# Kernel tuning notes

Hardware: AMD Instinct MI355X
Metric: run time of the kernel (lower is better)

Reference implementation:

```python
"""Hybrid decoder trunk: Griffin RG-LRU layers followed by stick-breaking attention layers that share one YOCO-style K/V.

Inputs: x (BATCH, SEQ, D_MODEL) float32 plus learned parameters (see setup_inputs).
Output: (BATCH, SEQ, D_MODEL).

Per layer (macaron): x += 1/2 SwiGLU(RMSNorm(x)); x += Mixer(RMSNorm(x)); x += 1/2 SwiGLU(RMSNorm(x)).
Layers 0..N_A-1 use the Griffin recurrent block (GeLU gate branch x [conv4 -> RG-LRU] branch).
The residual stream after the last RG-LRU layer is normed and projected ONCE to keys/values
(per-head RMS-normed keys) that every later stick-breaking layer attends to with its own queries.
"""
import jax, jax.numpy as jnp
from jax import lax

D_MODEL = 1024
BATCH = 4
SEQ = 4096
DEPTH = 2

N_A = DEPTH // 2
N_B = DEPTH - N_A
D_FF = 2816
LRU_WIDTH = D_MODEL
LRU_BLOCKS = 4
LRU_BW = LRU_WIDTH // LRU_BLOCKS
CONV_W = 4
LRU_C = 8.0
N_HEADS = 16
HEAD_DIM = 64
D_ATTN = N_HEADS * HEAD_DIM
Q_BLOCK = 128
EPS = 1e-6


def rms_norm(x, gain):
    xf = x.astype(jnp.float32)
    y = xf * lax.rsqrt(jnp.mean(xf * xf, axis=-1, keepdims=True) + EPS)
    return (y * gain.astype(jnp.float32)).astype(x.dtype)


def swiglu(h, w13, w2):
    gate, up = jnp.split(h @ w13, 2, axis=-1)
    return (jax.nn.silu(gate) * up) @ w2


def causal_depthwise_conv(x, w, b):
    S = x.shape[1]
    xp = jnp.pad(x, ((0, 0), (CONV_W - 1, 0), (0, 0)))
    y = b
    for k in range(CONV_W):
        y = y + w[k] * xp[:, k:k + S]
    return y


def block_diag_linear(x, w, b):
    Bt, S, _ = x.shape
    xb = x.reshape(Bt, S, LRU_BLOCKS, LRU_BW)
    y = jnp.einsum('bsnc,ncd->bsnd', xb, w).reshape(Bt, S, LRU_WIDTH)
    return y + b


def linear_recurrence(a, u):
    def step(h, au):
        a_t, u_t = au
        h = a_t * h + u_t
        return h, h
    h0 = jnp.zeros((a.shape[0], a.shape[2]), jnp.float32)
    _, hs = lax.scan(step, h0, (jnp.swapaxes(a, 0, 1), jnp.swapaxes(u, 0, 1)))
    return jnp.swapaxes(hs, 0, 1)


def rglru_block(h, w_in, conv_w, conv_b, w_r, b_r, w_i, b_i, lam, w_out):
    gate_br, rec = jnp.split(h @ w_in, 2, axis=-1)
    gate_br = jax.nn.gelu(gate_br)
    xc = causal_depthwise_conv(rec, conv_w, conv_b)
    r = jax.nn.sigmoid(block_diag_linear(xc, w_r, b_r))
    i = jax.nn.sigmoid(block_diag_linear(xc, w_i, b_i))
    log_a = -LRU_C * r.astype(jnp.float32) * jax.nn.softplus(-lam.astype(jnp.float32))
    a = jnp.exp(log_a)
    mult = jnp.sqrt(-jnp.expm1(2.0 * log_a))
    u = mult * (i * xc).astype(jnp.float32)
    hs = linear_recurrence(a, u)
    y = hs.astype(h.dtype) * gate_br
    return y @ w_out


def heads(t):
    Bt, S, _ = t.shape
    return t.reshape(Bt, S, N_HEADS, HEAD_DIM).transpose(0, 2, 1, 3)


def shared_kv(x, kv_gain, w_kv, k_gain):
    hkv = rms_norm(x, kv_gain)
    k, v = jnp.split(hkv @ w_kv, 2, axis=-1)
    k = rms_norm(heads(k), k_gain)
    return k, heads(v)


def stick_breaking_attention(q, k, v):
    S = q.shape[2]
    scale = HEAD_DIM ** -0.5
    outs = []
    for blk in range(S // Q_BLOCK):
        q0 = blk * Q_BLOCK
        end = q0 + Q_BLOCK
        z = jnp.einsum('bhqd,bhkd->bhqk', q[:, :, q0:end], k[:, :, :end]).astype(jnp.float32) * scale
        t_pos = q0 + jnp.arange(Q_BLOCK)[:, None]
        s_pos = jnp.arange(end)[None, :]
        mask = s_pos < t_pos
        log_stay = jnp.where(mask, -jax.nn.softplus(z), 0.0)
        stay_after = lax.cumsum(log_stay, axis=3, reverse=True) - log_stay
        log_w = jax.nn.log_sigmoid(z) + stay_after
        w = jnp.where(mask, jnp.exp(log_w), 0.0)
        o = jnp.einsum('bhqk,bhkd->bhqd', w, v[:, :, :end].astype(jnp.float32))
        outs.append(o.astype(v.dtype))
    return jnp.concatenate(outs, axis=2)


def stick_breaking_block(h, k, v, w_q, q_gain, w_o):
    q = rms_norm(heads(h @ w_q), q_gain)
    o = stick_breaking_attention(q, k, v)
    Bt, _, S, _ = o.shape
    o = o.transpose(0, 2, 1, 3).reshape(Bt, S, D_ATTN)
    return o @ w_o


def setup_inputs(seed: int = 0) -> dict:
    key = jax.random.key(seed)
    keys = jax.random.split(key, 32)
    counter = [0]
    f32 = jnp.float32

    def nk():
        k = keys[counter[0]]
        counter[0] += 1
        return k

    def w(shape, fan_in, scale=1.0):
        return jax.random.normal(nk(), shape, f32) * (scale * fan_in ** -0.5)

    def gain(shape):
        return 1.0 + 0.02 * jax.random.normal(nk(), shape, f32)

    def bias(shape):
        return 0.02 * jax.random.normal(nk(), shape, f32)

    a0 = jax.random.uniform(nk(), (N_A, LRU_WIDTH), f32, 0.9, 0.999)
    return {
        "x": jax.random.normal(nk(), (BATCH, SEQ, D_MODEL), f32),
        "ffn1_norm": gain((DEPTH, D_MODEL)),
        "ffn1_w13": w((DEPTH, D_MODEL, 2 * D_FF), D_MODEL),
        "ffn1_w2": w((DEPTH, D_FF, D_MODEL), D_FF, 0.5),
        "mix_norm": gain((DEPTH, D_MODEL)),
        "a_w_in": w((N_A, D_MODEL, 2 * LRU_WIDTH), D_MODEL),
        "a_conv_w": w((N_A, CONV_W, LRU_WIDTH), CONV_W),
        "a_conv_b": bias((N_A, LRU_WIDTH)),
        "a_w_r": w((N_A, LRU_BLOCKS, LRU_BW, LRU_BW), LRU_BW),
        "a_b_r": bias((N_A, LRU_WIDTH)),
        "a_w_i": w((N_A, LRU_BLOCKS, LRU_BW, LRU_BW), LRU_BW),
        "a_b_i": bias((N_A, LRU_WIDTH)),
        "a_lambda": jnp.log(a0) - jnp.log1p(-a0),
        "a_w_out": w((N_A, LRU_WIDTH, D_MODEL), LRU_WIDTH),
        "kv_norm": gain((D_MODEL,)),
        "w_kv": w((D_MODEL, 2 * D_ATTN), D_MODEL),
        "k_norm": gain((HEAD_DIM,)),
        "b_w_q": w((N_B, D_MODEL, D_ATTN), D_MODEL),
        "q_norm": gain((N_B, HEAD_DIM)),
        "b_w_o": w((N_B, D_ATTN, D_MODEL), D_ATTN),
        "ffn2_norm": gain((DEPTH, D_MODEL)),
        "ffn2_w13": w((DEPTH, D_MODEL, 2 * D_FF), D_MODEL),
        "ffn2_w2": w((DEPTH, D_FF, D_MODEL), D_FF, 0.5),
    }


def reference(x, ffn1_norm, ffn1_w13, ffn1_w2, mix_norm, a_w_in, a_conv_w, a_conv_b,
              a_w_r, a_b_r, a_w_i, a_b_i, a_lambda, a_w_out, kv_norm, w_kv, k_norm,
              b_w_q, q_norm, b_w_o, ffn2_norm, ffn2_w13, ffn2_w2):
    k_shared = None
    v_shared = None
    for l in range(DEPTH):
        if l == N_A:
            k_shared, v_shared = shared_kv(x, kv_norm, w_kv, k_norm)
        x = x + 0.5 * swiglu(rms_norm(x, ffn1_norm[l]), ffn1_w13[l], ffn1_w2[l])
        h = rms_norm(x, mix_norm[l])
        if l < N_A:
            x = x + rglru_block(h, a_w_in[l], a_conv_w[l], a_conv_b[l], a_w_r[l], a_b_r[l],
                                a_w_i[l], a_b_i[l], a_lambda[l], a_w_out[l])
        else:
            j = l - N_A
            x = x + stick_breaking_block(h, k_shared, v_shared, b_w_q[j], q_norm[j], b_w_o[j])
        x = x + 0.5 * swiglu(rms_norm(x, ffn2_norm[l]), ffn2_w13[l], ffn2_w2[l])
    return x
```

## Files before the change

### kernel.hip

```cpp
#include <hip/hip_runtime.h>
#include <hip/hip_cooperative_groups.h>
#include <cstdio>
#include <cstdint>
#include <cmath>
namespace cg = cooperative_groups;

#ifndef MK_COOP
#define MK_COOP 1
#endif

#define LAS __attribute__((address_space(3)))
typedef unsigned short bf16_t;
typedef short bf16x8 __attribute__((ext_vector_type(8)));
typedef float f32x4 __attribute__((ext_vector_type(4)));
typedef float f32x2 __attribute__((ext_vector_type(2)));
typedef float f32x16 __attribute__((ext_vector_type(16)));
typedef unsigned u32x4 __attribute__((ext_vector_type(4)));
typedef unsigned u32x2 __attribute__((ext_vector_type(2)));

constexpr int BATCH = 4, SEQ = 4096, D = 1024, FF = 2816, NH = 16, HD = 64;
constexpr int M = BATCH * SEQ;
constexpr float EPS = 1e-6f;
constexpr float LOG2E = 1.4426950408889634f, LN2 = 0.6931471805599453f;

// ... 38 lines not shown
struct Unit { int pm, pn; };
struct Gemm { const bf16_t* A; const bf16_t* Bt; int M, N, K, lda, adiv; };

struct StaticOrder {
    int nM, nN, nwg, G, c;
    __device__ void init(int M_, int N_, int G_, int c_) { nM = M_ / BM; nN = N_ / BM; nwg = nM * nN; G = G_; c = c_; }
    __device__ bool next(int i, Unit& u) const {
        const long L = (long)i * G + c; if (L >= nwg) return false;
        int wgid = (int)L; { const int q = nwg / NXCD, r = nwg % NXCD, xcd = wgid % NXCD, off = wgid / NXCD; wgid = (xcd < r ? xcd * (q + 1) : r * (q + 1) + (xcd - r) * q) + off; }
        const int nig = WGM * nN, gid = wgid / nig, fm = gid * WGM, gsz = (nM - fm) < WGM ? (nM - fm) : WGM;
        u.pm = fm + ((wgid % nig) % gsz); u.pn = (wgid % nig) / gsz; return true;
    }
};

template <class Epi, bool ALIGN_EPI>
__device__ __forceinline__ void gemm_phase(LAS unsigned char* lds, const Gemm g, const StaticOrder& S, const Epi& E) {
    const int tid = threadIdx.x, wid = __builtin_amdgcn_readfirstlane(tid >> 6), lane = tid & 63, wr = wid >> 2, wc = wid & 3, fr = lane & 15, fq = lane >> 4;
    const int K = g.K, nt = K / BK, lda = g.lda;
    unsigned voffA[2], voffB[2];
#pragma unroll
    for (int i = 0; i < 2; ++i) { int R, C; stage_rc(tid * 16 + i * 8192, R, C); const int Rb = (R & ~31) + perm32(R & 31);
        voffA[i] = (unsigned)(R * lda + C) * 2u; voffB[i] = (unsigned)(Rb * K + C) * 2u; }
    const size_t kstep = (size_t)(BK * 2);
    const size_t hA = (size_t)HALF * lda * 2, hB = (size_t)HALF * K * 2;
    const size_t tA = 2 * hA, tB = 2 * hB;
    const unsigned ldsw = (unsigned)wid * 1024u;
    const int aoff = lds_byte(wr * 64 + fr, fq * 8), boff = lds_byte(wc * 32 + fr, fq * 8);
#define PG8_SA(b, h) (((b) * 2 + (h)) * HTB)
#define PG8_SB(b, h) ((4 + (b) * 2 + (h)) * HTB)
#define PG8_STAGE(bufoff, gbase, voff) do { _Pragma("unroll") for (int _i = 0; _i < 2; ++_i) \
        __builtin_amdgcn_global_load_lds((const unsigned*)((const char*)(gbase) + (voff)[_i]), (LAS unsigned*)(lds + (bufoff) + ldsw + _i * 8192), 16, 0, 0); } while (0)
#define PG8_LDA(dst, b, h) do { _Pragma("unroll") for (int m = 0; m < 4; ++m) _Pragma("unroll") for (int k = 0; k < 2; ++k) dst[m][k] = *(const LAS bf16x8*)(lds + PG8_SA(b, h) + aoff + m * 2048 + k * 1024); } while (0)
#define PG8_LDB(dst, b, h) do { _Pragma("unroll") for (int n = 0; n < 2; ++n) _Pragma("unroll") for (int k = 0; k < 2; ++k) dst[n][k] = *(const LAS bf16x8*)(lds + PG8_SB(b, h) + boff + n * 2048 + k * 1024); } while (0)
#define PG8_MMA(ai, bj, At, Bt) do { __builtin_amdgcn_s_setprio(1); _Pragma("unroll") for (int m = 0; m < 4; ++m) _Pragma("unroll") for (int n = 0; n < 2; ++n) _Pragma("unroll") for (int k = 0; k < 2; ++k) \
        acc[ai][bj][m][n] = __builtin_amdgcn_mfma_f32_16x16x32_bf16(Bt[n][k], At[m][k], acc[ai][bj][m][n], 0, 0, 0); __builtin_amdgcn_s_setprio(0); } while (0)
#define PG8_WAIT_V(n) asm volatile("s_waitcnt vmcnt(" #n ")" ::: "memory")
#define PG8_WAIT_L(n) asm volatile("s_waitcnt lgkmcnt(" #n ")" ::: "memory")
#define PG8_BAR __builtin_amdgcn_s_barrier()
#define PG8_SCHED __builtin_amdgcn_sched_barrier(0)
#define PG8_ABASE(u) ((const char*)g.A + (size_t)(u).pm * tA + (g.adiv ? (size_t)((u).pn / g.adiv) * K * 2 : (size_t)0))
#define PG8_BBASE(u) ((const char*)g.Bt + (size_t)(u).pn * tB)
    Unit cur, nxt; int ui = 0;
    if (!S.next(0, cur)) return;
    f32x4 acc[2][2][4][2];
#pragma unroll
    for (int a = 0; a < 2; ++a)
#pragma unroll
        for (int b = 0; b < 2; ++b)
#pragma unroll
            for (int m = 0; m < 4; ++m)
#pragma unroll
                for (int n = 0; n < 2; ++n) acc[a][b][m][n] = (f32x4){0.f, 0.f, 0.f, 0.f};
    bf16x8 At[4][2], B0[2][2], B1[2][2];
    const char* cA = PG8_ABASE(cur); const char* cB = PG8_BBASE(cur);
    PG8_STAGE(PG8_SB(0, 0), cB, voffB); PG8_STAGE(PG8_SB(0, 1), cB + hB, voffB); PG8_STAGE(PG8_SA(0, 0), cA, voffA); PG8_STAGE(PG8_SA(0, 1), cA + hA, voffA);
    if (wr == 1) PG8_BAR;
    PG8_WAIT_V(2); PG8_BAR;
    PG8_STAGE(PG8_SB(1, 0), cB + kstep, voffB); PG8_STAGE(PG8_SA(1, 0), cA + kstep, voffA); PG8_STAGE(PG8_SB(1, 1), cB + hB + kstep, voffB);
    PG8_WAIT_V(6); PG8_BAR;
    for (;;) {
        const bool has_next = S.next(ui + 1, nxt);
        const char* nA = has_next ? PG8_ABASE(nxt) : cA; const char* nB = has_next ? PG8_BBASE(nxt) : cB;
#pragma unroll 1
        for (int t = 0; t < nt; t += 2) {
            const bool last = (t == nt - 2);
            const char* a1 = cA + (size_t)(t + 1) * kstep;
            const char* a2 = last ? nA : cA + (size_t)(t + 2) * kstep; const char* b2 = last ? nB : cB + (size_t)(t + 2) * kstep;
            const char* a3 = a2 + kstep; const char* b3 = b2 + kstep;
            PG8_LDB(B0, 0, 0); PG8_LDB(B1, 0, 1); PG8_SCHED; PG8_LDA(At, 0, 0); PG8_STAGE(PG8_SA(1, 1), a1 + hA, voffA);
            PG8_WAIT_V(8); PG8_WAIT_L(0); PG8_BAR; PG8_MMA(0, 0, At, B0); PG8_MMA(0, 1, At, B1); PG8_BAR; PG8_SCHED;
            PG8_LDA(At, 0, 1); PG8_STAGE(PG8_SB(0, 0), b2, voffB); PG8_STAGE(PG8_SB(0, 1), b2 + hB, voffB); PG8_STAGE(PG8_SA(0, 0), a2, voffA);
            PG8_WAIT_V(8); PG8_WAIT_L(0); PG8_BAR; PG8_MMA(1, 0, At, B0); PG8_MMA(1, 1, At, B1); PG8_BAR; PG8_SCHED;
            PG8_LDB(B0, 1, 0); PG8_LDB(B1, 1, 1); PG8_SCHED; PG8_LDA(At, 1, 0); PG8_STAGE(PG8_SA(0, 1), a2 + hA, voffA);
            PG8_WAIT_V(8); PG8_WAIT_L(0); PG8_BAR; PG8_MMA(0, 0, At, B0); PG8_MMA(0, 1, At, B1); PG8_BAR; PG8_SCHED;
            PG8_LDA(At, 1, 1); PG8_STAGE(PG8_SB(1, 0), b3, voffB); PG8_STAGE(PG8_SB(1, 1), b3 + hB, voffB); PG8_STAGE(PG8_SA(1, 0), a3, voffA);
            PG8_WAIT_V(8); PG8_WAIT_L(0); PG8_BAR; PG8_MMA(1, 0, At, B0); PG8_MMA(1, 1, At, B1); PG8_BAR; PG8_SCHED;
        }
        if constexpr (ALIGN_EPI) { if (wr == 0) PG8_BAR; }
        E(acc, cur, wr, wc, fr, fq);
        if (!has_next) break;
#pragma unroll
        for (int a = 0; a < 2; ++a)
#pragma unroll
            for (int b = 0; b < 2; ++b)
#pragma unroll
                for (int m = 0; m < 4; ++m)
#pragma unroll
                    for (int n = 0; n < 2; ++n) acc[a][b][m][n] = (f32x4){0.f, 0.f, 0.f, 0.f};
        cur = nxt; cA = nA; cB = nB; ++ui;
        if constexpr (ALIGN_EPI) { if (wr == 1) PG8_BAR; }
    }
    PG8_WAIT_V(0);
    if constexpr (!ALIGN_EPI) { if (wr == 0) PG8_BAR; }
    PG8_BAR;
#undef PG8_SA
#undef PG8_SB
#undef PG8_STAGE
#undef PG8_LDA
#undef PG8_LDB
#undef PG8_MMA
#undef PG8_WAIT_V
#undef PG8_WAIT_L
#undef PG8_BAR
#undef PG8_SCHED
#undef PG8_ABASE
#undef PG8_BBASE
}

typedef f32x4 Acc[2][2][4][2];
__device__ __forceinline__ float rstd_of(const float* ss, int row) { return 1.0f / sqrtf(ss[row] * (1.0f / D) + EPS); }

__device__ __forceinline__ void rstd8(const float* ss, int rbase, float (&rs)[2][4]) {
    float t[2][4];
#pragma unroll
    for (int ai = 0; ai < 2; ++ai)
#pragma unroll
        for (int m = 0; m < 4; ++m) t[ai][m] = ss[rbase + ai * HALF + m * 16];
#pragma unroll
    for (int ai = 0; ai < 2; ++ai)
#pragma unroll
        for (int m = 0; m < 4; ++m) rs[ai][m] = 1.0f / sqrtf(t[ai][m] * (1.0f / D) + EPS);
}
__device__ __forceinline__ void epi_swiglu(const Acc& acc, int pm, int pnf, int wr, int wc, int fr, int fq, const float* ss, bf16_t* act) {
    const int col = pnf * 128 + wc * 32 + 8 * fq;
    float rs8[2][4]; rstd8(ss, pm * BM + wr * 64 + fr, rs8);
#pragma unroll
    for (int ai = 0; ai < 2; ++ai)
#pragma unroll
        for (int m = 0; m < 4; ++m) {
            const int row = pm * BM + ai * HALF + wr * 64 + m * 16 + fr; const float rs = rs8[ai][m];
            float o[8];
#pragma unroll
            for (int n = 0; n < 2; ++n)
#pragma unroll
                for (int j = 0; j < 4; ++j) { const float gt = acc[ai][0][m][n][j] * rs, up = acc[ai][1][m][n][j] * rs; o[n * 4 + j] = gt * sigm(gt) * up; }
            u32x4 w; w.x = cvt_pk_bf16(o[0], o[1]); w.y = cvt_pk_bf16(o[2], o[3]); w.z = cvt_pk_bf16(o[4], o[5]); w.w = cvt_pk_bf16(o[6], o[7]);
            __builtin_nontemporal_store(w, (u32x4*)(act + (size_t)row * FF + col));
        }
}
struct EpiSwiglu { const float* ss; bf16_t* act;
    __device__ __forceinline__ void operator()(const Acc& acc, const Unit& u, int wr, int wc, int fr, int fq) const { epi_swiglu(acc, u.pm, u.pn, wr, wc, fr, fq, ss, act); } };

template <bool IN_F32, bool FINAL> struct EpiResid { const float* xin; float* xout; bf16_t* xb; float* ssn; float alpha;
    __device__ __forceinline__ void operator()(const Acc& acc, const Unit& u, int wr, int wc, int fr, int fq) const {
        const size_t cbase = (size_t)u.pn * BM + wc * 32 + 8 * fq;
#pragma unroll
        for (int ai = 0; ai < 2; ++ai) {
            f32x4 xr[4][2][2];
#pragma unroll
            for (int m = 0; m < 4; ++m)
#pragma unroll
                for (int bj = 0; bj < 2; ++bj) {
                    const size_t off = (size_t)(u.pm * BM + ai * HALF + wr * 64 + m * 16 + fr) * D + cbase + bj * HALF;
                    if (IN_F32) { xr[m][bj][0] = *(const f32x4*)(xin + off); xr[m][bj][1] = *(const f32x4*)(xin + off + 4); }
                    else { const u32x4 xw = *(const u32x4*)(xb + off); xr[m][bj][0] = __builtin_bit_cast(f32x4, xw); }
                }
#pragma unroll
            for (int m = 0; m < 4; ++m) {
                const int row = u.pm * BM + ai * HALF + wr * 64 + m * 16 + fr; float sq = 0.f;
#pragma unroll
                for (int bj = 0; bj < 2; ++bj) {
                    const size_t off = (size_t)row * D + cbase + bj * HALF;
                    f32x4 x0, x1;
                    if (IN_F32) { x0 = xr[m][bj][0]; x1 = xr[m][bj][1]; }
                    else { const u32x4 xw = __builtin_bit_cast(u32x4, xr[m][bj][0]); x0 = (f32x4){bf_lo(xw.x), bf_hi(xw.x), bf_lo(xw.y), bf_hi(xw.y)}; x1 = (f32x4){bf_lo(xw.z), bf_hi(xw.z), bf_lo(xw.w), bf_hi(xw.w)}; }
                    const f32x4 y0 = x0 + acc[ai][bj][m][0] * alpha, y1 = x1 + acc[ai][bj][m][1] * alpha;
                    if (FINAL) { *(f32x4*)(xout + off) = y0; *(f32x4*)(xout + off + 4) = y1; }
                    else {
                        sq += (y0[0] * y0[0] + y0[1] * y0[1]) + (y0[2] * y0[2] + y0[3] * y0[3]) + (y1[0] * y1[0] + y1[1] * y1[1]) + (y1[2] * y1[2] + y1[3] * y1[3]);
                        u32x4 w; w.x = cvt_pk_bf16(y0[0], y0[1]); w.y = cvt_pk_bf16(y0[2], y0[3]); w.z = cvt_pk_bf16(y1[0], y1[1]); w.w = cvt_pk_bf16(y1[2], y1[3]);
                        *(u32x4*)(xb + off) = w;
                    }
                }
                if (!FINAL) { sq += __shfl_xor(sq, 16); sq += __shfl_xor(sq, 32); if (fq == 0) atomicAdd(ssn + row, sq); }
            }
        }
    } };
typedef EpiResid<true, false> EpiResidIn; typedef EpiResid<false, false> EpiResidMid; typedef EpiResid<false, true> EpiResidOut;

struct EpiWin { const float* ss; bf16_t* gb; bf16_t* rec;
    __device__ __forceinline__ void operator()(const Acc& acc, const Unit& u, int wr, int wc, int fr, int fq) const {
        const bool isg = u.pn < 4; const int ct = (u.pn & 3) * BM;
        float rs8[2][4]; rstd8(ss, u.pm * BM + wr * 64 + fr, rs8);
#pragma unroll
        for (int ai = 0; ai < 2; ++ai)
#pragma unroll
            for (int m = 0; m < 4; ++m) {
                const int row = u.pm * BM + ai * HALF + wr * 64 + m * 16 + fr; const float rs = rs8[ai][m];
#pragma unroll
                for (int bj = 0; bj < 2; ++bj) {
                    const size_t off = (size_t)row * D + ct + bj * HALF + wc * 32 + 8 * fq;
                    const f32x4 v0 = acc[ai][bj][m][0] * rs, v1 = acc[ai][bj][m][1] * rs;
                    if (isg) { u32x4 w; w.x = cvt_pk_bf16(gelu_tanh(v0[0]), gelu_tanh(v0[1])); w.y = cvt_pk_bf16(gelu_tanh(v0[2]), gelu_tanh(v0[3]));
                        w.z = cvt_pk_bf16(gelu_tanh(v1[0]), gelu_tanh(v1[1])); w.w = cvt_pk_bf16(gelu_tanh(v1[2]), gelu_tanh(v1[3])); *(u32x4*)(gb + off) = w; }
                    else { u32x4 w; w.x = cvt_pk_bf16(v0[0], v0[1]); w.y = cvt_pk_bf16(v0[2], v0[3]); w.z = cvt_pk_bf16(v1[0], v1[1]); w.w = cvt_pk_bf16(v1[2], v1[3]); *(u32x4*)(rec + off) = w; }
                }
            }
    } };

struct EpiGate { const bf16_t* xc; const float* b_r; const float* b_i; const float* sp8; bf16_t* aout; bf16_t* uout;
    __device__ __forceinline__ void operator()(const Acc& acc, const Unit& u, int wr, int wc, int fr, int fq) const {
        const int ch = u.pn * 128 + wc * 32 + 8 * fq;
        float br[8], bi[8], sp[8];
#pragma unroll
        for (int n = 0; n < 2; ++n) { const f32x4 a_ = *(const f32x4*)(b_r + ch + 4 * n), b_ = *(const f32x4*)(b_i + ch + 4 * n), c_ = *(const f32x4*)(sp8 + ch + 4 * n);
#pragma unroll
            for (int j = 0; j < 4; ++j) { br[4 * n + j] = a_[j]; bi[4 * n + j] = b_[j]; sp[4 * n + j] = c_[j]; } }
        u32x4 xcw[2][4];
#pragma unroll
        for (int ai = 0; ai < 2; ++ai)
#pragma unroll
            for (int m = 0; m < 4; ++m) xcw[ai][m] = *(const u32x4*)(xc + (size_t)(u.pm * BM + ai * HALF + wr * 64 + m * 16 + fr) * D + ch);
#pragma unroll
        for (int ai = 0; ai < 2; ++ai)
#pragma unroll
            for (int m = 0; m < 4; ++m) {
                const int row = u.pm * BM + ai * HALF + wr * 64 + m * 16 + fr; const size_t off = (size_t)row * D + ch;
                const u32x4 xw = xcw[ai][m];
                const float xv[8] = {bf_lo(xw.x), bf_hi(xw.x), bf_lo(xw.y), bf_hi(xw.y), bf_lo(xw.z), bf_hi(xw.z), bf_lo(xw.w), bf_hi(xw.w)};
                float av[8], uv[8];
#pragma unroll
                for (int j = 0; j < 8; ++j) {
                    const float r = sigm(acc[ai][0][m][j >> 2][j & 3] + br[j]), ig = sigm(acc[ai][1][m][j >> 2][j & 3] + bi[j]);
                    const float la2 = r * sp[j];
                    const float a = __builtin_amdgcn_exp2f(la2);
                    av[j] = la2; uv[j] = __builtin_amdgcn_sqrtf(fmaxf(1.0f - a * a, 0.f)) * ig * xv[j];
                }
                u32x4 wa; wa.x = cvt_pk_bf16(av[0], av[1]); wa.y = cvt_pk_bf16(av[2], av[3]); wa.z = cvt_pk_bf16(av[4], av[5]); wa.w = cvt_pk_bf16(av[6], av[7]);
                *(u32x4*)(aout + off) = wa;
                u32x4 w; w.x = cvt_pk_bf16(uv[0], uv[1]); w.y = cvt_pk_bf16(uv[2], uv[3]); w.z = cvt_pk_bf16(uv[4], uv[5]); w.w = cvt_pk_bf16(uv[6], uv[7]);
                *(u32x4*)(uout + off) = w;
            }
    } };

__device__ __forceinline__ void epi_headnorm(const Acc& acc, int pm, int pnh, int wr, int wc, int fr, int fq, const float* ss, const float* gain, float oscale, bf16_t* out) {
    const int head = 4 * pnh + wc;
    float sc[2][4]; rstd8(ss, pm * BM + wr * 64 + fr, sc);
#pragma unroll
    for (int ai = 0; ai < 2; ++ai)
#pragma unroll
        for (int m = 0; m < 4; ++m) {
            const float rs = sc[ai][m];
            float sq = 0.f;
#pragma unroll
            for (int bj = 0; bj < 2; ++bj)
#pragma unroll
                for (int n = 0; n < 2; ++n) { const f32x4 v = acc[ai][bj][m][n]; sq += (v[0] * v[0] + v[1] * v[1]) + (v[2] * v[2] + v[3] * v[3]); }
            sq += __shfl_xor(sq, 16); sq += __shfl_xor(sq, 32);
            sc[ai][m] = rs * oscale / sqrtf(sq * rs * rs * (1.0f / HD) + EPS);
        }
#pragma unroll
    for (int bj = 0; bj < 2; ++bj) {
        const f32x4 g0 = *(const f32x4*)(gain + 32 * bj + 8 * fq), g1 = *(const f32x4*)(gain + 32 * bj + 8 * fq + 4);
#pragma unroll
        for (int ai = 0; ai < 2; ++ai)
#pragma unroll
            for (int m = 0; m < 4; ++m) {
                const int row = pm * BM + ai * HALF + wr * 64 + m * 16 + fr;
                const f32x4 v0 = acc[ai][bj][m][0] * g0 * sc[ai][m], v1 = acc[ai][bj][m][1] * g1 * sc[ai][m];
                u32x4 w; w.x = cvt_pk_bf16(v0[0], v0[1]); w.y = cvt_pk_bf16(v0[2], v0[3]); w.z = cvt_pk_bf16(v1[0], v1[1]); w.w = cvt_pk_bf16(v1[2], v1[3]);
                *(u32x4*)(out + (size_t)row * D + head * HD + 32 * bj + 8 * fq) = w;
                asm volatile("" ::: "memory");
            }
    }
}
struct EpiQ { const float* ss; const float* gain; bf16_t* q;
    __device__ __forceinline__ void operator()(const Acc& acc, const Unit& u, int wr, int wc, int fr, int fq) const { epi_headnorm(acc, u.pm, u.pn, wr, wc, fr, fq, ss, gain, 0.125f * LOG2E, q); } };
struct EpiKvSwiglu { const float* ss; const float* kgain; bf16_t* kout; bf16_t* vt; bf16_t* act;
    __device__ __forceinline__ void operator()(const Acc& acc, const Unit& u, int wr, int wc, int fr, int fq) const {
        if (u.pn >= 8) { epi_swiglu(acc, u.pm, u.pn - 8, wr, wc, fr, fq, ss, act); return; }
        if (u.pn < 4) { epi_headnorm(acc, u.pm, u.pn, wr, wc, fr, fq, ss, kgain, 1.0f, kout); return; }
        const int head = 4 * (u.pn - 4) + wc;
        float rs8[2][4]; rstd8(ss, u.pm * BM + wr * 64 + fr, rs8);
        const int row0 = u.pm * BM + wr * 64 + fr, b = row0 / SEQ, s0 = row0 % SEQ;
        bf16_t* base = vt + ((size_t)(b * NH + head) * HD + 8 * fq) * SEQ + s0;
#pragma unroll
        for (int bj = 0; bj < 2; ++bj)
#pragma unroll
            for (int j = 0; j < 8; ++j) {
                bf16_t* p = base + (size_t)(32 * bj + j) * SEQ;
#pragma unroll
                for (int ai = 0; ai < 2; ++ai)
#pragma unroll
                    for (int m = 0; m < 4; ++m) p[ai * HALF + m * 16] = (bf16_t)(cvt_pk_bf16(acc[ai][bj][m][j >> 2][j & 3] * rs8[ai][m], 0.f) & 0xffffu);
                asm volatile("" ::: "memory");
            }
    } };
}


#define XB_TMO      128
#define XB_XCNT(j)  (256  + 64 * (j))
#define XB_XSUB(j)  (1280 + 64 * (j))
#define XB_XGEN(j)  (2304 + 64 * (j))
#define XB_TOP      3328
#define XB_TOPGEN   3392
#define XCD_BAR_WORDS 3456
#define XB_SPIN_CAP (1u << 18)
__device__ __forceinline__ unsigned xb_ld(unsigned* p)              { return __hip_atomic_load(p, __ATOMIC_RELAXED, __HIP_MEMORY_SCOPE_AGENT); }
__device__ __forceinline__ unsigned xb_add(unsigned* p, unsigned v) { return __hip_atomic_fetch_add(p, v, __ATOMIC_RELAXED, __HIP_MEMORY_SCOPE_AGENT); }
__device__ __forceinline__ unsigned xb_xcc_id() { return (unsigned)__builtin_amdgcn_s_getreg((3 << 11) | 20) & 0xFu; }
#define XB_SPIN(cond, bar) do { unsigned _sp = 0; while (cond) { __builtin_amdgcn_s_sleep(1); \
    if ((++_sp & 255u) == 0u) { if (xb_ld(&(bar)[XB_TMO])) break; if (_sp > XB_SPIN_CAP) { atomicAdd(&(bar)[XB_TMO], 1u); break; } } } } while (0)
struct XcdBarrier { unsigned* bar; unsigned x; volatile LAS unsigned* st; };
__device__ __forceinline__ XcdBarrier xcd_barrier_post(unsigned* bar, volatile LAS unsigned* st) {
    XcdBarrier b; b.bar = bar; b.x = xb_xcc_id(); b.st = st;
    if (threadIdx.x == 0) (void)xb_add(&bar[XB_XCNT(b.x)], 1u);
    return b;
}
__device__ __forceinline__ void xcd_barrier_complete(unsigned* bar, unsigned x, unsigned& nloc, unsigned& nx) {
    const unsigned G = gridDim.x * gridDim.y * gridDim.z;
    unsigned sum, cnt, mine, sp = 0u;
    for (;;) {
        sum = 0u; cnt = 0u; mine = 0u;
#pragma unroll
        for (unsigned j = 0; j < 16; ++j) { const unsigned c = xb_ld(&bar[XB_XCNT(j)]); sum += c; cnt += (c > 0u) ? 1u : 0u; mine = (j == x) ? c : mine; }
        if (sum == G) break;
        __builtin_amdgcn_s_sleep(1);
        if ((++sp & 255u) == 0u) { if (xb_ld(&bar[XB_TMO])) break; if (sp > XB_SPIN_CAP) { atomicAdd(&bar[XB_TMO], 1u); break; } }
    }
    nloc = mine > 0u ? mine : 1u; nx = cnt > 0u ? cnt : 1u;
}
__device__ __forceinline__ void xcd_barrier(const XcdBarrier& b) {
    asm volatile("s_waitcnt vmcnt(0)" ::: "memory");
    __syncthreads();
    if (threadIdx.x == 0) {
// ... 166 lines not shown
#pragma unroll
            for (int e = 0; e < 8; ++e) h = pp[e] * h + hh[e];
        }
        for (; j < ck; ++j) h = pc[(b0 + j) * 256 + cgp] * h + hl[(b0 + j) * 256 + cgp];
#pragma unroll 8
        for (int t = 0; t < SC_L; ++t) { const size_t off = (row0 + t) * D + 4 * cgp; const u32x2 aw = *(const u32x2*)(av + off); const f32x4 aa = {__builtin_amdgcn_exp2f(bf_lo(aw.x)), __builtin_amdgcn_exp2f(bf_hi(aw.x)), __builtin_amdgcn_exp2f(bf_lo(aw.y)), __builtin_amdgcn_exp2f(bf_hi(aw.y))}; const u32x2 uw = *(const u32x2*)(uv + off);
            const f32x4 uu = {bf_lo(uw.x), bf_hi(uw.x), bf_lo(uw.y), bf_hi(uw.y)}; h = aa * h + uu;
            const u32x2 gw = *(const u32x2*)(gb + off); u32x2 o; o.x = cvt_pk_bf16(h[0] * bf_lo(gw.x), h[1] * bf_hi(gw.x)); o.y = cvt_pk_bf16(h[2] * bf_lo(gw.y), h[3] * bf_hi(gw.y));
            *(u32x2*)(yb + off) = o; }
    }
}

constexpr float SB_TINY = 5.42e-20f;
struct SbFrag { bf16x8 kf[4]; bf16x8 vf[2][2]; };
constexpr int ATT_KSTR = 1088, ATT_VOFF = 4 * ATT_KSTR, ATT_SLOT = ATT_VOFF + 4096, WAVE_LDS = 2 * ATT_SLOT;
__device__ __forceinline__ void sb_dma(LAS unsigned char* slot, const bf16_t* kg, const bf16_t* vg, int k0) {
    const bf16_t* k = kg + (size_t)k0 * D; const bf16_t* v = vg + k0;
#define SB_GLDS(g, o) __builtin_amdgcn_global_load_lds((const unsigned*)(g), (LAS unsigned*)(slot + (o)), 16, 0, 0)
    SB_GLDS(k, 0); SB_GLDS(k + 8 * D, ATT_KSTR); SB_GLDS(k + 16 * D, 2 * ATT_KSTR); SB_GLDS(k + 24 * D, 3 * ATT_KSTR);
    SB_GLDS(v, ATT_VOFF); SB_GLDS(v + (size_t)16 * SEQ, ATT_VOFF + 1024); SB_GLDS(v + (size_t)32 * SEQ, ATT_VOFF + 2048); SB_GLDS(v + (size_t)48 * SEQ, ATT_VOFF + 3072);
#undef SB_GLDS
}
template <int N> __device__ __forceinline__ void sb_wait() { asm volatile("s_waitcnt vmcnt(%0)" :: "n"(N) : "memory"); }
struct SbAddr { int k[4]; int v[4]; };
__device__ __forceinline__ void sb_read(SbFrag& f, const LAS unsigned char* slot, const SbAddr& ad) {
#pragma unroll
    for (int d0 = 0; d0 < 4; ++d0) f.kf[d0] = *(const LAS bf16x8*)(slot + ad.k[d0]);
#pragma unroll
    for (int dh = 0; dh < 2; ++dh)
#pragma unroll
        for (int mm = 0; mm < 2; ++mm) f.vf[dh][mm] = *(const LAS bf16x8*)(slot + ad.v[dh * 2 + mm]);
}
template <bool DIAG> __device__ __forceinline__ void sb_tile(const SbFrag& f, const bf16x8 (&qf)[4], f32x16& o0, f32x16& o1, float& carry, int lim, int hi) {
    f32x16 s;
#pragma unroll
    for (int r = 0; r < 16; ++r) s[r] = 0.f;
#pragma unroll
    for (int d0 = 0; d0 < 4; ++d0) s = __builtin_amdgcn_mfma_f32_32x32x16_bf16(f.kf[d0], qf[d0], s, 0, 0, 0);
    float wv[16]; float run = 1.f;
#pragma unroll
    for (int r = 15; r >= 0; --r) {
        float stay = __builtin_amdgcn_rcpf(1.0f + __builtin_amdgcn_exp2f(s[r]));
        float beta = 1.0f - stay;
        if (DIAG) { const bool ok = r < lim; stay = ok ? stay : 1.0f; beta = ok ? beta : 0.f; }
        wv[r] = beta * run; run *= stay;
    }
    const float other = __shfl_xor(run, 32);
    const float base = carry * (hi == 0 ? other : 1.0f);
    carry *= run * other;
    u32x4 p0, p1;
    p0.x = cvt_pk_bf16(wv[0] * base, wv[1] * base); p0.y = cvt_pk_bf16(wv[2] * base, wv[3] * base); p0.z = cvt_pk_bf16(wv[4] * base, wv[5] * base); p0.w = cvt_pk_bf16(wv[6] * base, wv[7] * base);
    p1.x = cvt_pk_bf16(wv[8] * base, wv[9] * base); p1.y = cvt_pk_bf16(wv[10] * base, wv[11] * base); p1.z = cvt_pk_bf16(wv[12] * base, wv[13] * base); p1.w = cvt_pk_bf16(wv[14] * base, wv[15] * base);
    const bf16x8 pa0 = __builtin_bit_cast(bf16x8, p0), pa1 = __builtin_bit_cast(bf16x8, p1);
    o0 = __builtin_amdgcn_mfma_f32_32x32x16_bf16(f.vf[0][0], pa0, o0, 0, 0, 0); o0 = __builtin_amdgcn_mfma_f32_32x32x16_bf16(f.vf[0][1], pa1, o0, 0, 0, 0);
    o1 = __builtin_amdgcn_mfma_f32_32x32x16_bf16(f.vf[1][0], pa0, o1, 0, 0, 0); o1 = __builtin_amdgcn_mfma_f32_32x32x16_bf16(f.vf[1][1], pa1, o1, 0, 0, 0);
}
__device__ __forceinline__ void sb_unit(const bf16_t* Q, const bf16_t* K, const bf16_t* VT, bf16_t* O, int b, int h, int qb, int lane, LAS unsigned char* slotA, LAS unsigned char* slotB, const SbAddr& ad) {
    const int j = lane & 31, hi = lane >> 5, q0 = qb * 32; const size_t rowbase = (size_t)b * SEQ;
    const bf16_t* qp = Q + (rowbase + q0 + j) * D + h * HD + 8 * hi;
    bf16x8 qf[4];
#pragma unroll
    for (int d0 = 0; d0 < 4; ++d0) qf[d0] = *(const bf16x8*)(qp + 16 * d0);
    const int k8w = lane >> 3, cw = (lane & 7) ^ k8w, aw = lane >> 4, d16w = 4 * ((lane >> 2) & 3) + aw, pw = (lane & 3) ^ aw;
    const bf16_t* kg = K + (rowbase + k8w) * D + h * HD + 8 * cw;
    const bf16_t* vg = VT + ((size_t)(b * NH + h) * HD + d16w) * SEQ + 8 * pw;
    f32x16 o0, o1;
#pragma unroll
    for (int r = 0; r < 16; ++r) { o0[r] = 0.f; o1[r] = 0.f; }
    float carry = 1.f;
    SbFrag f;
    sb_dma(slotA, kg, vg, q0);
    sb_dma(slotB, kg, vg, qb > 0 ? q0 - 32 : 0);
    sb_wait<8>(); sb_read(f, slotA, ad);
    sb_tile<true>(f, qf, o0, o1, carry, j - 16 * hi, hi);
    for (int kt = qb - 1; kt >= 0; kt -= 2) {
        sb_dma(slotA, kg, vg, (kt > 0 ? kt - 1 : 0) * 32);
        sb_wait<8>(); sb_read(f, slotB, ad);
        sb_tile<false>(f, qf, o0, o1, carry, 64, hi);
        if (kt == 0 || __all(carry < SB_TINY)) break;
        sb_dma(slotB, kg, vg, (kt > 1 ? kt - 2 : 0) * 32);
        sb_wait<8>(); sb_read(f, slotA, ad);
        sb_tile<false>(f, qf, o0, o1, carry, 64, hi);
        if (__all(carry < SB_TINY)) break;
    }
    sb_wait<0>();
    unsigned char* orow = (unsigned char*)(O + (rowbase + q0 + j) * D + h * HD) + (hi ? 16 : 0);
#pragma unroll
    for (int k = 0; k < 8; k += 2) {
        const int g = k & 3;
        u32x2 a, bq;
        if (k < 4) { a.x = cvt_pk_bf16(o0[4 * g], o0[4 * g + 1]); a.y = cvt_pk_bf16(o0[4 * g + 2], o0[4 * g + 3]); bq.x = cvt_pk_bf16(o0[4 * g + 4], o0[4 * g + 5]); bq.y = cvt_pk_bf16(o0[4 * g + 6], o0[4 * g + 7]); }
        else       { a.x = cvt_pk_bf16(o1[4 * g], o1[4 * g + 1]); a.y = cvt_pk_bf16(o1[4 * g + 2], o1[4 * g + 3]); bq.x = cvt_pk_bf16(o1[4 * g + 4], o1[4 * g + 5]); bq.y = cvt_pk_bf16(o1[4 * g + 6], o1[4 * g + 7]); }
        auto rx = __builtin_amdgcn_permlane32_swap(a.x, bq.x, false, false); auto ry = __builtin_amdgcn_permlane32_swap(a.y, bq.y, false, false);
        u32x4 w; w.x = rx[0]; w.y = ry[0]; w.z = rx[1]; w.w = ry[1];
        *(u32x4*)(orow + 16 * k) = w;
    }
}
__device__ __forceinline__ void attn_phase(const Args& a, const Frame& F) {
    const bf16_t* Q = (const bf16_t*)(a.ws + WS_Q); const bf16_t* K = (const bf16_t*)(a.ws + WS_K); const bf16_t* VT = (const bf16_t*)(a.ws + WS_VT); bf16_t* O = (bf16_t*)(a.ws + WS_O);
    constexpr int NQB = SEQ / 32, NU = BATCH * NH * NQB;
    LAS unsigned char* slotA = F.lds + F.wave * WAVE_LDS;
    SbAddr ad;
    { const int j = F.lane & 31, hi = F.lane >> 5, key = 16 * ((j >> 2) & 1) + (j & 3) + 4 * (j >> 3), ki = key >> 3, k8 = key & 7;
#pragma unroll
      for (int d0 = 0; d0 < 4; ++d0) ad.k[d0] = ki * ATT_KSTR + (8 * k8 + ((2 * d0 + hi) ^ k8)) * 16;
#pragma unroll
      for (int dh = 0; dh < 2; ++dh)
#pragma unroll
          for (int mm = 0; mm < 2; ++mm) { const int dd = 32 * dh + j, vi = dd >> 4, d16 = dd & 15, a_ = d16 & 3, b_ = d16 >> 2, p = 2 * hi + mm; ad.v[dh * 2 + mm] = ATT_VOFF + vi * 1024 + (16 * a_ + 4 * b_ + (p ^ a_)) * 16; } }
    for (int u = F.gw; u < NU; u += F.NGW) { const int bh = u / NQB, qb = u % NQB; sb_unit(Q, K, VT, O, bh / NH, bh % NH, qb, F.lane, slotA, slotA + ATT_SLOT, ad); }
}

__global__ void __launch_bounds__(NTHR) fwd_kernel(Args args) {
    extern __shared__ __attribute__((aligned(16))) unsigned char lds_raw[];
    Frame F; F.lds = (LAS unsigned char*)lds_raw; F.tid = threadIdx.x; F.lane = F.tid & 63; F.wave = __builtin_amdgcn_readfirstlane(F.tid >> 6);
    F.G = gridDim.x; F.gw = blockIdx.x * NWAVES + F.wave; F.NGW = F.G * NWAVES;
    unsigned char* ws = args.ws;
    float* ss = (float*)(ws + WS_SS);
    const int lo = args.ph_lo, hi = args.ph_hi;
#if MK_COOP
    cg::grid_group grid = cg::this_grid();
    volatile LAS unsigned* MISC = (volatile LAS unsigned*)(F.lds + MISC_OFF);
    if (F.tid < 16) MISC[F.tid] = 0u;
    __syncthreads();
    const XcdBarrier xbar = xcd_barrier_post((unsigned*)ws, MISC + 8);
    if (hi > N_PHASES) grid.sync();
#define SEAM(k) do { if (lo <= (k) && (k) + 1 < hi) xcd_barrier(xbar); } while (0)
#else
#define SEAM(k) do { } while (0)
#endif
#ifndef PH_MASK
#define PH_MASK 0x3ffff
#endif
#define IN(k) (((PH_MASK >> (k)) & 1) && lo <= (k) && (k) < hi)
    using namespace pg8;
    bf16_t* XB = (bf16_t*)(ws + WS_XB); bf16_t* ACT = (bf16_t*)(ws + WS_ACT);
    const int bx = blockIdx.x;
#define RUN_GEMM(EPI, ALIGN, Aptr, Bptr, N_, K_, lda_, adiv_, ...) do { Gemm g{(const bf16_t*)(Aptr), (const bf16_t*)(Bptr), M, (N_), (K_), (lda_), (adiv_)}; StaticOrder S; S.init(M, (N_), F.G, bx); \
        EPI E{__VA_ARGS__}; gemm_phase<EPI, ALIGN>(F.lds, g, S, E); } while (0)

#ifndef DUP_MASK
#define DUP_MASK 0
#endif
#if MK_COOP
#define REDO_BAR() xcd_barrier(xbar)
#else
#define REDO_BAR() do { } while (0)
#endif
#define PHASE(k, ...) do { if (IN(k)) { __VA_ARGS__; if ((DUP_MASK >> (k)) & 1) { REDO_BAR(); __VA_ARGS__; } } SEAM(k); } while (0)
// ... 48 lines not shown
```

Before: 1.388 ms.

## Prefetch RMS row statistics before epilogue and transpose attention output MFMA operands

Moves the per-row sum-of-squares loads used by RMSNorm-folding epilogues out of the epilogue and issues them right after the next unit is selected, so their latency can hide behind the GEMM main loop. It also swaps the A/B operands of the stick-breaking P·V MFMAs, so the output accumulator ends up transposed. The old permlane-based packed 16-byte stores are replaced with scalar 2-byte bf16 stores per element. The scalar stores trade wide writes for many narrow ones, which may raise store traffic.

```diff
diff --git a/kernel.hip b/kernel.hip
--- a/kernel.hip
+++ b/kernel.hip
@@ -114,6 +114,14 @@
 #pragma unroll
                 for (int n = 0; n < 2; ++n) acc[a][b][m][n] = (f32x4){0.f, 0.f, 0.f, 0.f};
     bf16x8 At[4][2], B0[2][2], B1[2][2];
+    float pre[2][4];
+#define PG8_PREFETCH(u) do { if constexpr (Epi::NEEDS_SS) { const float* _p = E.ss + (u).pm * BM + wr * 64 + fr; \
+        _Pragma("unroll") for (int _m = 0; _m < 4; ++_m) pre[0][_m] = _p[_m * 16]; } \
+        else { _Pragma("unroll") for (int _m = 0; _m < 4; ++_m) pre[0][_m] = 0.f; } } while (0)
+#define PG8_PREFETCH2(u) do { if constexpr (Epi::NEEDS_SS) { const float* _p = E.ss + (u).pm * BM + wr * 64 + fr + HALF; \
+        _Pragma("unroll") for (int _m = 0; _m < 4; ++_m) pre[1][_m] = _p[_m * 16]; } \
+        else { _Pragma("unroll") for (int _m = 0; _m < 4; ++_m) pre[1][_m] = 0.f; } } while (0)
+    PG8_PREFETCH(cur);
     const char* cA = PG8_ABASE(cur); const char* cB = PG8_BBASE(cur);
     PG8_STAGE(PG8_SB(0, 0), cB, voffB); PG8_STAGE(PG8_SB(0, 1), cB + hB, voffB); PG8_STAGE(PG8_SA(0, 0), cA, voffA); PG8_STAGE(PG8_SA(0, 1), cA + hA, voffA);
     if (wr == 1) PG8_BAR;
@@ -139,7 +147,8 @@
             PG8_WAIT_V(8); PG8_WAIT_L(0); PG8_BAR; PG8_MMA(1, 0, At, B0); PG8_MMA(1, 1, At, B1); PG8_BAR; PG8_SCHED;
         }
         if constexpr (ALIGN_EPI) { if (wr == 0) PG8_BAR; }
-        E(acc, cur, wr, wc, fr, fq);
+        PG8_PREFETCH2(cur);
+        E(acc, cur, wr, wc, fr, fq, pre);
         if (!has_next) break;
 #pragma unroll
         for (int a = 0; a < 2; ++a)
@@ -150,6 +159,7 @@
 #pragma unroll
                     for (int n = 0; n < 2; ++n) acc[a][b][m][n] = (f32x4){0.f, 0.f, 0.f, 0.f};
         cur = nxt; cA = nA; cB = nB; ++ui;
+        PG8_PREFETCH(cur);
         if constexpr (ALIGN_EPI) { if (wr == 1) PG8_BAR; }
     }
     PG8_WAIT_V(0);
@@ -166,31 +176,28 @@
 #undef PG8_BAR
 #undef PG8_SCHED
 #undef PG8_ABASE
+#undef PG8_PREFETCH
+#undef PG8_PREFETCH2
 #undef PG8_BBASE
 }
 
 typedef f32x4 Acc[2][2][4][2];
 __device__ __forceinline__ float rstd_of(const float* ss, int row) { return 1.0f / sqrtf(ss[row] * (1.0f / D) + EPS); }
 
-__device__ __forceinline__ void rstd8(const float* ss, int rbase, float (&rs)[2][4]) {
-    float t[2][4];
+typedef float Pre8[2][4];
+__device__ __forceinline__ void rstd8(const Pre8& t, float (&rs)[2][4]) {
 #pragma unroll
     for (int ai = 0; ai < 2; ++ai)
 #pragma unroll
-        for (int m = 0; m < 4; ++m) t[ai][m] = ss[rbase + ai * HALF + m * 16];
+        for (int m = 0; m < 4; ++m) rs[ai][m] = 1.0f / sqrtf(t[ai][m] * (1.0f / D) + EPS);
+}
+__device__ __forceinline__ void epi_swiglu(const Acc& acc, int pm, int pnf, int wr, int wc, int fr, int fq, const Pre8& pre, bf16_t* act) {
+    const int col = pnf * 128 + wc * 32 + 8 * fq;
 #pragma unroll
     for (int ai = 0; ai < 2; ++ai)
 #pragma unroll
-        for (int m = 0; m < 4; ++m) rs[ai][m] = 1.0f / sqrtf(t[ai][m] * (1.0f / D) + EPS);
-}
-__device__ __forceinline__ void epi_swiglu(const Acc& acc, int pm, int pnf, int wr, int wc, int fr, int fq, const float* ss, bf16_t* act) {
-    const int col = pnf * 128 + wc * 32 + 8 * fq;
-    float rs8[2][4]; rstd8(ss, pm * BM + wr * 64 + fr, rs8);
-#pragma unroll
-    for (int ai = 0; ai < 2; ++ai)
-#pragma unroll
         for (int m = 0; m < 4; ++m) {
-            const int row = pm * BM + ai * HALF + wr * 64 + m * 16 + fr; const float rs = rs8[ai][m];
+            const int row = pm * BM + ai * HALF + wr * 64 + m * 16 + fr; const float rs = 1.0f / sqrtf(pre[ai][m] * (1.0f / D) + EPS);
             float o[8];
 #pragma unroll
             for (int n = 0; n < 2; ++n)
@@ -200,11 +207,11 @@
             __builtin_nontemporal_store(w, (u32x4*)(act + (size_t)row * FF + col));
         }
 }
-struct EpiSwiglu { const float* ss; bf16_t* act;
-    __device__ __forceinline__ void operator()(const Acc& acc, const Unit& u, int wr, int wc, int fr, int fq) const { epi_swiglu(acc, u.pm, u.pn, wr, wc, fr, fq, ss, act); } };
-
-template <bool IN_F32, bool FINAL> struct EpiResid { const float* xin; float* xout; bf16_t* xb; float* ssn; float alpha;
-    __device__ __forceinline__ void operator()(const Acc& acc, const Unit& u, int wr, int wc, int fr, int fq) const {
+struct EpiSwiglu { static constexpr bool NEEDS_SS = true; const float* ss; bf16_t* act;
+    __device__ __forceinline__ void operator()(const Acc& acc, const Unit& u, int wr, int wc, int fr, int fq, const Pre8& pre) const { epi_swiglu(acc, u.pm, u.pn, wr, wc, fr, fq, pre, act); } };
+
+template <bool IN_F32, bool FINAL> struct EpiResid { static constexpr bool NEEDS_SS = false; const float* xin; float* xout; bf16_t* xb; float* ssn; float alpha;
+    __device__ __forceinline__ void operator()(const Acc& acc, const Unit& u, int wr, int wc, int fr, int fq, const Pre8&) const {
         const size_t cbase = (size_t)u.pn * BM + wc * 32 + 8 * fq;
 #pragma unroll
         for (int ai = 0; ai < 2; ++ai) {
@@ -240,15 +247,14 @@
     } };
 typedef EpiResid<true, false> EpiResidIn; typedef EpiResid<false, false> EpiResidMid; typedef EpiResid<false, true> EpiResidOut;
 
-struct EpiWin { const float* ss; bf16_t* gb; bf16_t* rec;
-    __device__ __forceinline__ void operator()(const Acc& acc, const Unit& u, int wr, int wc, int fr, int fq) const {
+struct EpiWin { static constexpr bool NEEDS_SS = true; const float* ss; bf16_t* gb; bf16_t* rec;
+    __device__ __forceinline__ void operator()(const Acc& acc, const Unit& u, int wr, int wc, int fr, int fq, const Pre8& pre) const {
         const bool isg = u.pn < 4; const int ct = (u.pn & 3) * BM;
-        float rs8[2][4]; rstd8(ss, u.pm * BM + wr * 64 + fr, rs8);
 #pragma unroll
         for (int ai = 0; ai < 2; ++ai)
 #pragma unroll
             for (int m = 0; m < 4; ++m) {
-                const int row = u.pm * BM + ai * HALF + wr * 64 + m * 16 + fr; const float rs = rs8[ai][m];
+                const int row = u.pm * BM + ai * HALF + wr * 64 + m * 16 + fr; const float rs = 1.0f / sqrtf(pre[ai][m] * (1.0f / D) + EPS);
 #pragma unroll
                 for (int bj = 0; bj < 2; ++bj) {
                     const size_t off = (size_t)row * D + ct + bj * HALF + wc * 32 + 8 * fq;
@@ -260,8 +266,8 @@
             }
     } };
 
-struct EpiGate { const bf16_t* xc; const float* b_r; const float* b_i; const float* sp8; bf16_t* aout; bf16_t* uout;
-    __device__ __forceinline__ void operator()(const Acc& acc, const Unit& u, int wr, int wc, int fr, int fq) const {
+struct EpiGate { static constexpr bool NEEDS_SS = false; const bf16_t* xc; const float* b_r; const float* b_i; const float* sp8; bf16_t* aout; bf16_t* uout;
+    __device__ __forceinline__ void operator()(const Acc& acc, const Unit& u, int wr, int wc, int fr, int fq, const Pre8&) const {
         const int ch = u.pn * 128 + wc * 32 + 8 * fq;
         float br[8], bi[8], sp[8];
 #pragma unroll
@@ -295,9 +301,9 @@
             }
     } };
 
-__device__ __forceinline__ void epi_headnorm(const Acc& acc, int pm, int pnh, int wr, int wc, int fr, int fq, const float* ss, const float* gain, float oscale, bf16_t* out) {
+__device__ __forceinline__ void epi_headnorm(const Acc& acc, int pm, int pnh, int wr, int wc, int fr, int fq, const Pre8& pre, const float* gain, float oscale, bf16_t* out) {
     const int head = 4 * pnh + wc;
-    float sc[2][4]; rstd8(ss, pm * BM + wr * 64 + fr, sc);
+    float sc[2][4]; rstd8(pre, sc);
 #pragma unroll
     for (int ai = 0; ai < 2; ++ai)
 #pragma unroll
@@ -326,14 +332,14 @@
             }
     }
 }
-struct EpiQ { const float* ss; const float* gain; bf16_t* q;
-    __device__ __forceinline__ void operator()(const Acc& acc, const Unit& u, int wr, int wc, int fr, int fq) const { epi_headnorm(acc, u.pm, u.pn, wr, wc, fr, fq, ss, gain, 0.125f * LOG2E, q); } };
-struct EpiKvSwiglu { const float* ss; const float* kgain; bf16_t* kout; bf16_t* vt; bf16_t* act;
-    __device__ __forceinline__ void operator()(const Acc& acc, const Unit& u, int wr, int wc, int fr, int fq) const {
-        if (u.pn >= 8) { epi_swiglu(acc, u.pm, u.pn - 8, wr, wc, fr, fq, ss, act); return; }
-        if (u.pn < 4) { epi_headnorm(acc, u.pm, u.pn, wr, wc, fr, fq, ss, kgain, 1.0f, kout); return; }
+struct EpiQ { static constexpr bool NEEDS_SS = true; const float* ss; const float* gain; bf16_t* q;
+    __device__ __forceinline__ void operator()(const Acc& acc, const Unit& u, int wr, int wc, int fr, int fq, const Pre8& pre) const { epi_headnorm(acc, u.pm, u.pn, wr, wc, fr, fq, pre, gain, 0.125f * LOG2E, q); } };
+struct EpiKvSwiglu { static constexpr bool NEEDS_SS = true; const float* ss; const float* kgain; bf16_t* kout; bf16_t* vt; bf16_t* act;
+    __device__ __forceinline__ void operator()(const Acc& acc, const Unit& u, int wr, int wc, int fr, int fq, const Pre8& pre) const {
+        if (u.pn >= 8) { epi_swiglu(acc, u.pm, u.pn - 8, wr, wc, fr, fq, pre, act); return; }
+        if (u.pn < 4) { epi_headnorm(acc, u.pm, u.pn, wr, wc, fr, fq, pre, kgain, 1.0f, kout); return; }
         const int head = 4 * (u.pn - 4) + wc;
-        float rs8[2][4]; rstd8(ss, u.pm * BM + wr * 64 + fr, rs8);
+        float rs8[2][4]; rstd8(pre, rs8);
         const int row0 = u.pm * BM + wr * 64 + fr, b = row0 / SEQ, s0 = row0 % SEQ;
         bf16_t* base = vt + ((size_t)(b * NH + head) * HD + 8 * fq) * SEQ + s0;
 #pragma unroll
@@ -606,8 +612,8 @@
     p0.x = cvt_pk_bf16(wv[0] * base, wv[1] * base); p0.y = cvt_pk_bf16(wv[2] * base, wv[3] * base); p0.z = cvt_pk_bf16(wv[4] * base, wv[5] * base); p0.w = cvt_pk_bf16(wv[6] * base, wv[7] * base);
     p1.x = cvt_pk_bf16(wv[8] * base, wv[9] * base); p1.y = cvt_pk_bf16(wv[10] * base, wv[11] * base); p1.z = cvt_pk_bf16(wv[12] * base, wv[13] * base); p1.w = cvt_pk_bf16(wv[14] * base, wv[15] * base);
     const bf16x8 pa0 = __builtin_bit_cast(bf16x8, p0), pa1 = __builtin_bit_cast(bf16x8, p1);
-    o0 = __builtin_amdgcn_mfma_f32_32x32x16_bf16(f.vf[0][0], pa0, o0, 0, 0, 0); o0 = __builtin_amdgcn_mfma_f32_32x32x16_bf16(f.vf[0][1], pa1, o0, 0, 0, 0);
-    o1 = __builtin_amdgcn_mfma_f32_32x32x16_bf16(f.vf[1][0], pa0, o1, 0, 0, 0); o1 = __builtin_amdgcn_mfma_f32_32x32x16_bf16(f.vf[1][1], pa1, o1, 0, 0, 0);
+    o0 = __builtin_amdgcn_mfma_f32_32x32x16_bf16(pa0, f.vf[0][0], o0, 0, 0, 0); o0 = __builtin_amdgcn_mfma_f32_32x32x16_bf16(pa1, f.vf[0][1], o0, 0, 0, 0);
+    o1 = __builtin_amdgcn_mfma_f32_32x32x16_bf16(pa0, f.vf[1][0], o1, 0, 0, 0); o1 = __builtin_amdgcn_mfma_f32_32x32x16_bf16(pa1, f.vf[1][1], o1, 0, 0, 0);
 }
 __device__ __forceinline__ void sb_unit(const bf16_t* Q, const bf16_t* K, const bf16_t* VT, bf16_t* O, int b, int h, int qb, int lane, LAS unsigned char* slotA, LAS unsigned char* slotB, const SbAddr& ad) {
     const int j = lane & 31, hi = lane >> 5, q0 = qb * 32; const size_t rowbase = (size_t)b * SEQ;
@@ -638,17 +644,10 @@
         if (__all(carry < SB_TINY)) break;
     }
     sb_wait<0>();
-    unsigned char* orow = (unsigned char*)(O + (rowbase + q0 + j) * D + h * HD) + (hi ? 16 : 0);
-#pragma unroll
-    for (int k = 0; k < 8; k += 2) {
-        const int g = k & 3;
-        u32x2 a, bq;
-        if (k < 4) { a.x = cvt_pk_bf16(o0[4 * g], o0[4 * g + 1]); a.y = cvt_pk_bf16(o0[4 * g + 2], o0[4 * g + 3]); bq.x = cvt_pk_bf16(o0[4 * g + 4], o0[4 * g + 5]); bq.y = cvt_pk_bf16(o0[4 * g + 6], o0[4 * g + 7]); }
-        else       { a.x = cvt_pk_bf16(o1[4 * g], o1[4 * g + 1]); a.y = cvt_pk_bf16(o1[4 * g + 2], o1[4 * g + 3]); bq.x = cvt_pk_bf16(o1[4 * g + 4], o1[4 * g + 5]); bq.y = cvt_pk_bf16(o1[4 * g + 6], o1[4 * g + 7]); }
-        auto rx = __builtin_amdgcn_permlane32_swap(a.x, bq.x, false, false); auto ry = __builtin_amdgcn_permlane32_swap(a.y, bq.y, false, false);
-        u32x4 w; w.x = rx[0]; w.y = ry[0]; w.z = rx[1]; w.w = ry[1];
-        *(u32x4*)(orow + 16 * k) = w;
-    }
+    bf16_t* op = O + (rowbase + q0) * D + h * HD + j;
+#pragma unroll
+    for (int r = 0; r < 16; ++r) { const int qr = (r & 3) + 8 * (r >> 2) + 4 * hi;
+        op[(size_t)qr * D] = (bf16_t)(cvt_pk_bf16(o0[r], 0.f) & 0xffffu); op[(size_t)qr * D + 32] = (bf16_t)(cvt_pk_bf16(o1[r], 0.f) & 0xffffu); }
 }
 __device__ __forceinline__ void attn_phase(const Args& a, const Frame& F) {
     const bf16_t* Q = (const bf16_t*)(a.ws + WS_Q); const bf16_t* K = (const bf16_t*)(a.ws + WS_K); const bf16_t* VT = (const bf16_t*)(a.ws + WS_VT); bf16_t* O = (bf16_t*)(a.ws + WS_O);
```

New measurement: 1.388 ms. About the same (-0.0%).
